# Optimization experiments

Hardware: AMD Instinct MI355X
Metric: run time of the kernel (lower is better)

Reference implementation:

```python
import math
import jax, jax.numpy as jnp
from jax import lax

D_MODEL = 1024
BATCH = 32
SEQ = 256
DEPTH = 4
DEC_BATCH = 8
DEC_SEQ = 4096
PAST_LEN = 256

GRID_W = 64
HEAD_DIM = 64
GQA_HEADS = 8
GQA_KV_HEADS = 2
GQA_GROUP = GQA_HEADS // GQA_KV_HEADS
GQA_WIDTH = GQA_HEADS * HEAD_DIM
CONV_WIDTH = D_MODEL // 4
DIFF_HEADS = 4
DIFF_QK_DIM = 32
DIFF_V_DIM = 2 * DIFF_QK_DIM
DIFF_WIDTH = DIFF_HEADS * DIFF_V_DIM
MIX_WIDTH = GQA_WIDTH + CONV_WIDTH + DIFF_WIDTH
IN_SIZES = (GQA_WIDTH, GQA_KV_HEADS * HEAD_DIM, GQA_KV_HEADS * HEAD_DIM,
            CONV_WIDTH, CONV_WIDTH, CONV_WIDTH,
            DIFF_HEADS * 2 * DIFF_QK_DIM, DIFF_HEADS * 2 * DIFF_QK_DIM, DIFF_WIDTH)
IN_WIDTH = sum(IN_SIZES)
D_FF = 2816
CONV_W = 3
Q_BLOCK = 128
ROPE_THETA = 10000.0
NORM_EPS = 1e-6
N_MOD = 6


def rms_norm(x, g):
    xf = x.astype(jnp.float32)
    y = xf * lax.rsqrt(jnp.mean(xf * xf, axis=-1, keepdims=True) + NORM_EPS)
    return (y * g.astype(jnp.float32)).astype(x.dtype)


def split_cols(z, sizes):
    out, s = [], 0
    for n in sizes:
        out.append(z[..., s:s + n])
        s += n
    return out


def dwconv3(x, w, b):
    t = x.shape[1]
    xp = jnp.pad(x, ((0, 0), (1, 1), (0, 0)))
    return xp[:, :t] * w[0] + xp[:, 1:t + 1] * w[1] + xp[:, 2:] * w[2] + b


def axial_rope_tables(n_rows, dim):
    row = jnp.repeat(jnp.arange(n_rows), GRID_W).astype(jnp.float32)
    col = jnp.tile(jnp.arange(GRID_W), n_rows).astype(jnp.float32)
    nf = dim // 4
    freqs = ROPE_THETA ** (-jnp.arange(nf, dtype=jnp.float32) / nf)
    ar = row[:, None] * freqs[None, :]
    ac = col[:, None] * freqs[None, :]
    ang = jnp.concatenate([ar, ar, ac, ac], axis=-1)
    return jnp.cos(ang), jnp.sin(ang)


def apply_rope(x, cos, sin):
    d = x.shape[-1]
    xr = x.reshape(*x.shape[:-1], 2, 2, d // 4)
    rot = jnp.stack([-xr[..., 1, :], xr[..., 0, :]], axis=-2).reshape(x.shape)
    bshape = (1, x.shape[1]) + (1,) * (x.ndim - 3) + (d,)
    return (x * cos.reshape(bshape) + rot * sin.reshape(bshape)).astype(x.dtype)


def over_query_blocks(fn, q):
    b, t = q.shape[:2]
    nb = t // Q_BLOCK
    qb = jnp.moveaxis(q.reshape(b, nb, Q_BLOCK, *q.shape[2:]), 1, 0)
    out = lax.map(fn, qb)
    return jnp.moveaxis(out, 0, 1).reshape(b, t, *out.shape[3:])


def gqa_attend(q, k, v):
    b, t = q.shape[:2]
    q5 = q.reshape(b, t, GQA_KV_HEADS, GQA_GROUP, HEAD_DIM)
    scale = HEAD_DIM ** -0.5

    def blk(qb):
        s = jnp.einsum('bqkgd,bskd->bkgqs', qb, k).astype(jnp.float32) * scale
        p = jax.nn.softmax(s, axis=-1).astype(v.dtype)
        return jnp.einsum('bkgqs,bskd->bqkgd', p, v)

    return over_query_blocks(blk, q5).reshape(b, t, GQA_WIDTH)


def diff_attend(q, k, v, lam):
    scale = DIFF_QK_DIM ** -0.5

    def blk(qb):
        s = jnp.einsum('bqhcd,bshcd->bhcqs', qb, k).astype(jnp.float32) * scale
        p = jax.nn.softmax(s, axis=-1)
        a = (p[:, :, 0] - lam * p[:, :, 1]).astype(v.dtype)
        return jnp.einsum('bhqs,bshd->bqhd', a, v)

    return over_query_blocks(blk, q)


def trunk_layer(x, cond, lam_init, rope, ctx, w_mod, b_mod, norm1_g, w_in, gqa_qn_g, gqa_kn_g,
                conv_w, conv_b, diff_qn_g, diff_kn_g, diff_lambda, diff_subln_g, w_out,
                norm2_g, ffn_up, ffn_conv_w, ffn_conv_b, ffn_down):
    b, t = x.shape[:2]
    mods = (jax.nn.silu(cond) @ w_mod + b_mod).reshape(cond.shape[0], 1, N_MOD, D_MODEL)
    sh1, sc1, g1, sh2, sc2, g2 = [mods[:, :, i] for i in range(N_MOD)]

    h = rms_norm(x, norm1_g) * (1 + sc1) + sh1
    z = h @ w_in
    qg, kg, vg, cb, cc, cu, qd, kd, vd = split_cols(z, IN_SIZES)
    qg = rms_norm(qg.reshape(b, t, GQA_HEADS, HEAD_DIM), gqa_qn_g)
    kg = rms_norm(kg.reshape(b, t, GQA_KV_HEADS, HEAD_DIM), gqa_kn_g)
    vg = vg.reshape(b, t, GQA_KV_HEADS, HEAD_DIM)
    qd = rms_norm(qd.reshape(b, t, DIFF_HEADS, 2, DIFF_QK_DIM), diff_qn_g)
    kd = rms_norm(kd.reshape(b, t, DIFF_HEADS, 2, DIFF_QK_DIM), diff_kn_g)
    vd = vd.reshape(b, t, DIFF_HEADS, DIFF_V_DIM)
    own = (kg, vg, kd, vd)

    if rope is None:
        kg_all, vg_all, kd_all, vd_all = kg, vg, kd, vd
    else:
        cos64, sin64, cos32, sin32 = rope
        qg = apply_rope(qg, cos64, sin64)
        qd = apply_rope(qd, cos32, sin32)
        ck_g, cv_g, ck_d, cv_d = ctx
        kg_all = jnp.concatenate([apply_rope(kg, cos64, sin64), ck_g.astype(kg.dtype)], axis=1)
        vg_all = jnp.concatenate([vg, cv_g.astype(vg.dtype)], axis=1)
        kd_all = jnp.concatenate([apply_rope(kd, cos32, sin32), ck_d.astype(kd.dtype)], axis=1)
        vd_all = jnp.concatenate([vd, cv_d.astype(vd.dtype)], axis=1)

    o_g = gqa_attend(qg, kg_all, vg_all)
    o_c = cb * dwconv3(cc * cu, conv_w, conv_b)
    lf = diff_lambda.astype(jnp.float32)
    lam = jnp.exp(jnp.sum(lf[0] * lf[1])) - jnp.exp(jnp.sum(lf[2] * lf[3])) + lam_init
    o_d = diff_attend(qd, kd_all, vd_all, lam)
    o_d = (rms_norm(o_d, diff_subln_g) * (1.0 - lam_init)).reshape(b, t, DIFF_WIDTH)
    x = x + g1 * (jnp.concatenate([o_g, o_c, o_d], axis=-1) @ w_out)

    h = rms_norm(x, norm2_g) * (1 + sc2) + sh2
    a, u = jnp.split(h @ ffn_up, 2, axis=-1)
    f = jax.nn.silu(dwconv3(a, ffn_conv_w, ffn_conv_b)) * u
    x = x + g2 * (f @ ffn_down)
    return x, own


def setup_inputs(seed: int = 0) -> dict:
    key = jax.random.key(seed)
    ks = jax.random.split(key, 32)
    f32 = jnp.float32
    nrm = lambda k, shape, s: jax.random.normal(k, shape, f32) * s
    return {
        'x_prompt': nrm(ks[0], (BATCH, SEQ, D_MODEL), 1.0),
        'x_sample': nrm(ks[1], (DEC_BATCH, DEC_SEQ, D_MODEL), 1.0),
        'cache_gqa_k': nrm(ks[2], (DEC_BATCH, DEPTH, PAST_LEN, GQA_KV_HEADS, HEAD_DIM), 1.0),
        'cache_gqa_v': nrm(ks[3], (DEC_BATCH, DEPTH, PAST_LEN, GQA_KV_HEADS, HEAD_DIM), 1.0),
        'cache_diff_k': nrm(ks[4], (DEC_BATCH, DEPTH, PAST_LEN, DIFF_HEADS, 2, DIFF_QK_DIM), 1.0),
        'cache_diff_v': nrm(ks[5], (DEC_BATCH, DEPTH, PAST_LEN, DIFF_HEADS, DIFF_V_DIM), 1.0),
        'c': nrm(ks[6], (DEC_BATCH, D_MODEL), 1.0),
        'c_ctx': nrm(ks[7], (D_MODEL,), 1.0),
        'w_mod': nrm(ks[8], (DEPTH, D_MODEL, N_MOD * D_MODEL), 0.5 * D_MODEL ** -0.5),
        'b_mod': nrm(ks[9], (DEPTH, N_MOD * D_MODEL), 0.01),
        'norm1_g': 1.0 + nrm(ks[10], (DEPTH, D_MODEL), 0.02),
        'w_in': nrm(ks[11], (DEPTH, D_MODEL, IN_WIDTH), D_MODEL ** -0.5),
        'gqa_qn_g': 1.0 + nrm(ks[12], (DEPTH, HEAD_DIM), 0.02),
        'gqa_kn_g': 1.0 + nrm(ks[13], (DEPTH, HEAD_DIM), 0.02),
        'conv_w': nrm(ks[14], (DEPTH, CONV_W, CONV_WIDTH), CONV_W ** -0.5),
        'conv_b': nrm(ks[15], (DEPTH, CONV_WIDTH), 0.01),
        'diff_qn_g': 1.0 + nrm(ks[16], (DEPTH, DIFF_QK_DIM), 0.02),
        'diff_kn_g': 1.0 + nrm(ks[17], (DEPTH, DIFF_QK_DIM), 0.02),
        'diff_lambda': nrm(ks[18], (DEPTH, 4, DIFF_QK_DIM), 0.1),
        'diff_subln_g': 1.0 + nrm(ks[19], (DEPTH, DIFF_V_DIM), 0.02),
        'w_out': nrm(ks[20], (DEPTH, MIX_WIDTH, D_MODEL), MIX_WIDTH ** -0.5),
        'norm2_g': 1.0 + nrm(ks[21], (DEPTH, D_MODEL), 0.02),
        'ffn_up': nrm(ks[22], (DEPTH, D_MODEL, 2 * D_FF), D_MODEL ** -0.5),
        'ffn_conv_w': nrm(ks[23], (DEPTH, CONV_W, D_FF), CONV_W ** -0.5),
        'ffn_conv_b': nrm(ks[24], (DEPTH, D_FF), 0.01),
        'ffn_down': nrm(ks[25], (DEPTH, D_FF, D_MODEL), D_FF ** -0.5),
    }


def reference(x_prompt, x_sample, cache_gqa_k, cache_gqa_v, cache_diff_k, cache_diff_v, c, c_ctx,
              w_mod, b_mod, norm1_g, w_in, gqa_qn_g, gqa_kn_g, conv_w, conv_b, diff_qn_g,
              diff_kn_g, diff_lambda, diff_subln_g, w_out, norm2_g, ffn_up, ffn_conv_w,
              ffn_conv_b, ffn_down):
    def layer_weights(l):
        return (w_mod[l], b_mod[l], norm1_g[l], w_in[l], gqa_qn_g[l], gqa_kn_g[l], conv_w[l],
                conv_b[l], diff_qn_g[l], diff_kn_g[l], diff_lambda[l], diff_subln_g[l], w_out[l],
                norm2_g[l], ffn_up[l], ffn_conv_w[l], ffn_conv_b[l], ffn_down[l])

    xp = x_prompt
    cond_ctx = c_ctx[None, :]
    ks_g, vs_g, ks_d, vs_d = [], [], [], []
    for l in range(DEPTH):
        lam_init = 0.8 - 0.6 * math.exp(-0.3 * l)
        xp, (kg, vg, kd, vd) = trunk_layer(xp, cond_ctx, lam_init, None, None, *layer_weights(l))
        ks_g.append(kg)
        vs_g.append(vg)
        ks_d.append(kd)
        vs_d.append(vd)
    new_gqa_k = jnp.stack(ks_g, axis=1)
    new_gqa_v = jnp.stack(vs_g, axis=1)
    new_diff_k = jnp.stack(ks_d, axis=1)
    new_diff_v = jnp.stack(vs_d, axis=1)

    n_rows = x_sample.shape[1] // GRID_W
    cos64, sin64 = axial_rope_tables(n_rows, HEAD_DIM)
    cos32, sin32 = axial_rope_tables(n_rows, DIFF_QK_DIM)
    rope = (cos64, sin64, cos32, sin32)
    xs = x_sample
    for l in range(DEPTH):
        lam_init = 0.8 - 0.6 * math.exp(-0.3 * l)
        ctx = (cache_gqa_k[:, l], cache_gqa_v[:, l], cache_diff_k[:, l], cache_diff_v[:, l])
        xs, _ = trunk_layer(xs, c, lam_init, rope, ctx, *layer_weights(l))

    return (xp, xs, new_gqa_k, new_gqa_v, new_diff_k, new_diff_v)
```

## Files before the change

kernel.hip:

```cpp
#include <hip/hip_runtime.h>
#include <hip/hip_cooperative_groups.h>
#include <cstdio>
#include <cstdint>
#include <cmath>
namespace cg = cooperative_groups;

#define LAS __attribute__((address_space(3)))
#define GAS __attribute__((address_space(1)))
typedef unsigned short bf16_t;
typedef short bf16x8 __attribute__((ext_vector_type(8)));
typedef short s16x4 __attribute__((ext_vector_type(4)));
typedef float f32x4 __attribute__((ext_vector_type(4)));
typedef float f32x16 __attribute__((ext_vector_type(16)));
typedef unsigned u32x4 __attribute__((ext_vector_type(4)));
typedef unsigned u32x2 __attribute__((ext_vector_type(2)));
typedef float f32x2 __attribute__((ext_vector_type(2)));
typedef __bf16 bf16x2_t __attribute__((ext_vector_type(2)));

__device__ __forceinline__ unsigned cvtpk(float lo, float hi) { f32x2 v = {lo, hi}; bf16x2_t b = __builtin_convertvector(v, bf16x2_t); return __builtin_bit_cast(unsigned, b); }
__device__ __forceinline__ int opaque_tid() { int t = threadIdx.x; asm volatile("" : "+v"(t)); return t; }
__device__ __forceinline__ float bf2f(unsigned short u) { return __uint_as_float(((unsigned)u) << 16); }

constexpr int DM = 1024, DEPTH = 4, NCOND = 9;
constexpr int M_CTX = 8192, M_ALL = 40960, NTM = 160;
// ... 144 lines not shown
struct EpiRes {
    const float* xin_ctx; const float* xin_lat; float* xout; const float* gate;
    __device__ __forceinline__ void operator()(const Acc& acc, const pg8::Unit& u, int wr, int wc, int fr, int fq, LAS unsigned char*) const {
        const TileInfo ti(u.pm);
        const int col0 = u.pn * 256 + wc * 32 + 4 * fq;
        const float* gp = gate + ti.ci * 6144 + col0;
        f32x4 g4[2][2];
#pragma unroll
        for (int bj = 0; bj < 2; ++bj)
#pragma unroll
            for (int n = 0; n < 2; ++n) g4[bj][n] = *(const GAS f32x4*)(gp + bj * 128 + n * 16);
        const float* xin = ti.lat ? xin_lat + (size_t)(u.pm * 256 - M_CTX) * DM : xin_ctx + (size_t)(u.pm * 256) * DM;
        float* xo = xout + (size_t)(u.pm * 256) * DM;
#pragma unroll
        for (int ai = 0; ai < 2; ++ai) {
            f32x4 xv[4][2][2];
#pragma unroll
            for (int m = 0; m < 4; ++m) {
                const size_t off = (size_t)(ai * 128 + wr * 64 + m * 16 + fr) * DM + col0;
#pragma unroll
                for (int bj = 0; bj < 2; ++bj)
#pragma unroll
                    for (int n = 0; n < 2; ++n) xv[m][bj][n] = *(const GAS f32x4*)(xin + off + bj * 128 + n * 16);
            }
#pragma unroll
            for (int m = 0; m < 4; ++m) {
                const size_t off = (size_t)(ai * 128 + wr * 64 + m * 16 + fr) * DM + col0;
#pragma unroll
                for (int bj = 0; bj < 2; ++bj)
#pragma unroll
                    for (int n = 0; n < 2; ++n) *(GAS f32x4*)(xo + off + bj * 128 + n * 16) = xv[m][bj][n] + g4[bj][n] * acc[ai][bj][m][n];
            }
            __builtin_amdgcn_sched_group_barrier(0x020, 16, 0);
            asm volatile("" ::: "memory");
            __builtin_amdgcn_sched_barrier(0);
        }
    }
};

struct EpiIn {
    int layer;
    const float *qn_g, *kn_g, *dqn_g, *dkn_g;
    const float *r64c, *r64s, *r32c, *r32s;
    bf16_t *QG, *QD, *KG, *VG, *KD, *VD, *CB, *PB;
    float* out;
    __device__ __forceinline__ void operator()(const Acc& acc, const pg8::Unit& u, int wr, int wc, int fr, int fq, LAS unsigned char*) const {
        const TileInfo ti(u.pm);
        const int pn = u.pn;
        const int rbase = wr * 64 + fr;
        if (pn < 2 || (pn == 2 && wc < 2)) {
            const bool isq = pn < 2;
            const float* gsrc = (isq ? qn_g : kn_g) + 4 * fq;
            const int head = isq ? 4 * pn + wc : wc;
#pragma unroll
            for (int ai = 0; ai < 2; ++ai)
#pragma unroll
                for (int m = 0; m < 4; ++m) {
                    const int rt = ai * 128 + m * 16 + rbase; const int t = ti.t0 + rt;
                    float ss = 0.f;
#pragma unroll
                    for (int bj = 0; bj < 2; ++bj)
#pragma unroll
                        for (int n = 0; n < 2; ++n) { const f32x4 v = acc[ai][bj][m][n]; ss += (v[0] * v[0] + v[1] * v[1]) + (v[2] * v[2] + v[3] * v[3]); }
                    ss += __shfl_xor(ss, 16); ss += __shfl_xor(ss, 32);
                    const float rstd = rsqrtf(ss * (1.f / 64.f) + EPS);
                    bf16_t* dst = isq ? QG + ((size_t)u.pm * 256 + rt) * 512 + head * 64 + 4 * fq : KG + ((ti.R * 2 + (long)head * ti.S + t) * 64) + 4 * fq;
                    float* o = out + OUT_GK + ((size_t)(ti.seq * 4 + layer) * 256 + t) * 128 + head * 64 + 4 * fq;
#pragma unroll
                    for (int bj = 0; bj < 2; ++bj) {
                        f32x4 y0 = acc[ai][bj][m][0] * rstd * *(const GAS f32x4*)(gsrc + 32 * bj), y1 = acc[ai][bj][m][1] * rstd * *(const GAS f32x4*)(gsrc + 32 * bj + 16);
                        if (!isq && !ti.lat) { *(GAS f32x4*)(o + 32 * bj) = y0; *(GAS f32x4*)(o + 32 * bj + 16) = y1; }
                        if (ti.lat) {
                            const int pos = bj ? (t & 63) : (t >> 6);
                            const f32x4 c4 = *(const GAS f32x4*)(r64c + pos * 16 + 4 * fq), s4 = *(const GAS f32x4*)(r64s + pos * 16 + 4 * fq);
                            const f32x4 o0 = y0 * c4 - y1 * s4, o1 = y1 * c4 + y0 * s4; y0 = o0; y1 = o1;
                        }
                        if (isq) { y0 = y0 * QSCALE_G; y1 = y1 * QSCALE_G; }
                        u32x2 w0, w1; w0.x = cvtpk(y0[0], y0[1]); w0.y = cvtpk(y0[2], y0[3]); w1.x = cvtpk(y1[0], y1[1]); w1.y = cvtpk(y1[2], y1[3]);
                        *(GAS u32x2*)(dst + 32 * bj) = w0; *(GAS u32x2*)(dst + 32 * bj + 16) = w1;
                    }
                    asm volatile("" ::: "memory");
                }
        } else if (pn == 2) {
            const int head = wc - 2;
#pragma unroll
            for (int ai = 0; ai < 2; ++ai)
#pragma unroll
                for (int m = 0; m < 4; ++m) {
                    const int rt = ai * 128 + m * 16 + rbase; const int t = ti.t0 + rt;
                    if (!ti.lat) {
                        float* o = out + OUT_GV + ((size_t)(ti.seq * 4 + layer) * 256 + t) * 128 + head * 64 + 4 * fq;
#pragma unroll
                        for (int bj = 0; bj < 2; ++bj)
#pragma unroll
                            for (int n = 0; n < 2; ++n) *(GAS f32x4*)(o + 32 * bj + 16 * n) = acc[ai][bj][m][n];
                    }
                    bf16_t* vp = VG + ((ti.R * 2 + (long)head * ti.S + t) * 64) + 4 * fq;
#pragma unroll
                    for (int bj = 0; bj < 2; ++bj)
#pragma unroll
                        for (int n = 0; n < 2; ++n) { const f32x4 v = acc[ai][bj][m][n]; u32x2 w; w.x = cvtpk(v[0], v[1]); w.y = cvtpk(v[2], v[3]); *(GAS u32x2*)(vp + 32 * bj + 16 * n) = w; }
                }
        } else if (pn == 3) {
#pragma unroll
            for (int ai = 0; ai < 2; ++ai)
#pragma unroll
                for (int m = 0; m < 4; ++m) {
                    const size_t grow = (size_t)u.pm * 256 + ai * 128 + m * 16 + rbase;
                    bf16_t* p = CB + grow * 256 + 32 * wc + 8 * fq;
#pragma unroll
                    for (int bj = 0; bj < 2; ++bj) { const f32x4 a = acc[ai][bj][m][0], b = acc[ai][bj][m][1]; u32x4 w; w.x = cvtpk(a[0], a[1]); w.y = cvtpk(a[2], a[3]); w.z = cvtpk(b[0], b[1]); w.w = cvtpk(b[2], b[3]); *(GAS u32x4*)(p + 128 * bj) = w; }
                }
        } else if (pn < 6) {
#pragma unroll
            for (int ai = 0; ai < 2; ++ai)
#pragma unroll
                for (int m = 0; m < 4; ++m) {
                    const size_t grow = (size_t)u.pm * 256 + ai * 128 + m * 16 + rbase;
                    bf16_t* p = PB + grow * 256 + 128 * (pn - 4) + 32 * wc + 8 * fq;
                    const f32x4 a = acc[ai][0][m][0] * acc[ai][1][m][0], b = acc[ai][0][m][1] * acc[ai][1][m][1];
                    u32x4 w; w.x = cvtpk(a[0], a[1]); w.y = cvtpk(a[2], a[3]); w.z = cvtpk(b[0], b[1]); w.w = cvtpk(b[2], b[3]); *(GAS u32x4*)p = w;
                }
        } else if (pn < 8) {
            const bool isq = pn == 6;
            const float* gsrc = isq ? dqn_g : dkn_g;
            const int a_ax = fq >> 1, ib = 4 * (fq & 1);
            const float* gp = gsrc + 16 * a_ax + ib;
            const int head = wc;
#pragma unroll
            for (int ai = 0; ai < 2; ++ai)
#pragma unroll
                for (int m = 0; m < 4; ++m) {
                    const int rt = ai * 128 + m * 16 + rbase; const int t = ti.t0 + rt; const size_t grow = (size_t)u.pm * 256 + rt;
#pragma unroll
                    for (int bj = 0; bj < 2; ++bj) {
                        float ss = 0.f;
#pragma unroll
                        for (int n = 0; n < 2; ++n) { const f32x4 v = acc[ai][bj][m][n]; ss += (v[0] * v[0] + v[1] * v[1]) + (v[2] * v[2] + v[3] * v[3]); }
                        ss += __shfl_xor(ss, 16); ss += __shfl_xor(ss, 32);
                        const float rstd = rsqrtf(ss * (1.f / 32.f) + EPS);
                        f32x4 y0 = acc[ai][bj][m][0] * rstd * *(const GAS f32x4*)gp, y1 = acc[ai][bj][m][1] * rstd * *(const GAS f32x4*)(gp + 8);
                        if (!isq && !ti.lat) {
                            float* o = out + OUT_DK + ((size_t)(ti.seq * 4 + layer) * 256 + t) * 256 + head * 64 + bj * 32 + 16 * a_ax + ib;
                            *(GAS f32x4*)(o) = y0; *(GAS f32x4*)(o + 8) = y1;
                        }
                        if (ti.lat) {
                            const int pos = a_ax ? (t & 63) : (t >> 6);
                            const f32x4 c4 = *(const GAS f32x4*)(r32c + pos * 8 + ib), s4 = *(const GAS f32x4*)(r32s + pos * 8 + ib);
                            const f32x4 o0 = y0 * c4 - y1 * s4, o1 = y1 * c4 + y0 * s4; y0 = o0; y1 = o1;
                        }
                        bf16_t* dst;
                        if (isq) { y0 = y0 * QSCALE_D; y1 = y1 * QSCALE_D; dst = QD + grow * 256 + head * 64 + bj * 32 + 16 * a_ax + ib; }
                        else dst = KD + ((ti.R * 8 + (long)(head * 2 + bj) * ti.S + t) * 32) + 16 * a_ax + ib;
                        u32x2 w0, w1; w0.x = cvtpk(y0[0], y0[1]); w0.y = cvtpk(y0[2], y0[3]); w1.x = cvtpk(y1[0], y1[1]); w1.y = cvtpk(y1[2], y1[3]);
                        *(GAS u32x2*)dst = w0; *(GAS u32x2*)(dst + 8) = w1;
                    }
                    asm volatile("" ::: "memory");
                }
        } else {
            const int head = wc;
#pragma unroll
            for (int ai = 0; ai < 2; ++ai)
#pragma unroll
                for (int m = 0; m < 4; ++m) {
                    const int rt = ai * 128 + m * 16 + rbase; const int t = ti.t0 + rt;
                    if (!ti.lat) {
                        float* o = out + OUT_DV + ((size_t)(ti.seq * 4 + layer) * 256 + t) * 256 + head * 64 + 8 * fq;
#pragma unroll
                        for (int bj = 0; bj < 2; ++bj) { *(GAS f32x4*)(o + 32 * bj) = acc[ai][bj][m][0]; *(GAS f32x4*)(o + 32 * bj + 4) = acc[ai][bj][m][1]; }
                    }
                    bf16_t* vp = VD + ((ti.R * 4 + (long)head * ti.S + t) * 64) + 8 * fq;
#pragma unroll
                    for (int bj = 0; bj < 2; ++bj) { const f32x4 a = acc[ai][bj][m][0], b = acc[ai][bj][m][1]; u32x4 w; w.x = cvtpk(a[0], a[1]); w.y = cvtpk(a[2], a[3]); w.z = cvtpk(b[0], b[1]); w.w = cvtpk(b[2], b[3]); *(GAS u32x4*)(vp + 32 * bj) = w; }
                }
        }
    }
};

__device__ __forceinline__ float dpp_ror1(float x) { return __int_as_float(__builtin_amdgcn_update_dpp(0, __float_as_int(x), 0x121, 0xf, 0xf, false)); }
__device__ __forceinline__ float dpp_ror15(float x) { return __int_as_float(__builtin_amdgcn_update_dpp(0, __float_as_int(x), 0x12F, 0xf, 0xf, false)); }
__device__ __forceinline__ float silu_f(float x) { return x * __builtin_amdgcn_rcpf(1.f + __builtin_amdgcn_exp2f(-x * LOG2E)); }
struct EpiUp {
    const float* cw; const float* cbias; bf16_t* F; float* EP; float* EA; float* EU;
    __device__ __forceinline__ void operator()(const Acc& acc, const pg8::Unit& u, int wr, int wc, int fr, int fq, LAS unsigned char* xlds) const {
        const TileInfo ti(u.pm);
        const int c0 = u.pn * 128 + wc * 32 + 8 * fq;
        LAS float* X = (LAS float*)xlds;
#pragma unroll
        for (int ai = 0; ai < 2; ++ai) {
            if (fr == 0) { LAS float* p = X + ((((ai * 2 + wr) * 4 + wc) * 2 + 0) * 4 + fq) * 8; *(LAS f32x4*)p = acc[ai][0][0][0]; *(LAS f32x4*)(p + 4) = acc[ai][0][0][1]; }
            if (fr == 15) { LAS float* p = X + ((((ai * 2 + wr) * 4 + wc) * 2 + 1) * 4 + fq) * 8; *(LAS f32x4*)p = acc[ai][0][3][0]; *(LAS f32x4*)(p + 4) = acc[ai][0][3][1]; }
        }
        asm volatile("s_waitcnt lgkmcnt(0)" ::: "memory"); __builtin_amdgcn_s_barrier(); asm volatile("" ::: "memory");
        f32x4 w0[2], w1[2], w2[2], bb[2];
#pragma unroll
        for (int n = 0; n < 2; ++n) { w0[n] = *(const GAS f32x4*)(cw + c0 + 4 * n); w1[n] = *(const GAS f32x4*)(cw + DFF + c0 + 4 * n); w2[n] = *(const GAS f32x4*)(cw + 2 * DFF + c0 + 4 * n); bb[n] = *(const GAS f32x4*)(cbias + c0 + 4 * n); }
        const bool has_prev = ti.lat && ti.t0 > 0, has_next = ti.lat && ti.t0 < 4096 - 256;
#pragma unroll
        for (int ai = 0; ai < 2; ++ai) {
            f32x4 pb[2] = {(f32x4){0.f, 0.f, 0.f, 0.f}, (f32x4){0.f, 0.f, 0.f, 0.f}}, nb[2] = {(f32x4){0.f, 0.f, 0.f, 0.f}, (f32x4){0.f, 0.f, 0.f, 0.f}};
            { const int seg = ai * 2 + wr;
              if (seg > 0) { const int ps = seg - 1; LAS float* p = X + ((((ps >> 1) * 2 + (ps & 1)) * 4 + wc) * 2 + 1) * 32 + fq * 8; pb[0] = *(LAS f32x4*)p; pb[1] = *(LAS f32x4*)(p + 4); }
              if (seg < 3) { const int ns = seg + 1; LAS float* p = X + ((((ns >> 1) * 2 + (ns & 1)) * 4 + wc) * 2 + 0) * 32 + fq * 8; nb[0] = *(LAS f32x4*)p; nb[1] = *(LAS f32x4*)(p + 4); } }
#pragma unroll
            for (int m = 0; m < 4; ++m) {
                const int rt = ai * 128 + wr * 64 + m * 16 + fr; const size_t grow = (size_t)u.pm * 256 + rt;
                f32x4 fo[2], cv[2];
#pragma unroll
                for (int n = 0; n < 2; ++n) {
                    const f32x4 a = acc[ai][0][m][n];
                    const f32x4 up = (m > 0) ? acc[ai][0][m > 0 ? m - 1 : 0][n] : pb[n];
// ... 413 lines not shown
#pragma unroll
    for (int r = 0; r < 16; ++r) {
        const float v0 = scr[r * 64] - A.lam * ob[0][r], v1 = scr[(16 + r) * 64] - A.lam * ob[1][r];
        ob[0][r] = v0; ob[1][r] = v1; ss[r] = v0 * v0 + v1 * v1;
    }
#pragma unroll
    for (int o = 1; o < 32; o <<= 1)
#pragma unroll
        for (int r = 0; r < 16; ++r) ss[r] += __shfl_xor(ss[r], o);
    const float g0 = A.subln_g[r32], g1 = A.subln_g[32 + r32], sc = 1.f - A.lam_init;
#pragma unroll
    for (int r = 0; r < 16; ++r) { const float rstd = rsqrtf(ss[r] * (1.f / 64.f) + EPS) * sc; ob[0][r] *= rstd * g0; ob[1][r] *= rstd * g1; }
    attn64::stage_store(ob, (abf*)(A.MIX + (grow0 + 32 * wave) * 1024 + 768 + 64 * hd), 1024, lds_generic, wave, lane, r32, h);
}

__device__ __forceinline__ void attn_phase(const AttnArgs& A, LAS char* lds, char* lds_generic, int G) {
    for (int u = blockIdx.x; u < 1920; u += G) {
        if (u < 512) { const int b = u & 7, r = u >> 3; attn_diff_unit(A, lds, lds_generic, 1, b, r >> 4, r & 15); }
        else if (u < 1536) { const int v = u - 512, b = v & 7, r = v >> 3; attn_gqa_unit(A, lds, lds_generic, 1, b, r & 7, r >> 3); }
        else if (u < 1664) { const int w = u - 1536; attn_diff_unit(A, lds, lds_generic, 0, w >> 2, w & 3, 0); }
        else { const int w = u - 1664; attn_gqa_unit(A, lds, lds_generic, 0, w >> 3, w & 7, 0); }
    }
    const int tid_c = opaque_tid();
    for (int idx = blockIdx.x * 512 + tid_c; idx < M_ALL * 32; idx += G * 512) {
        const int row = idx >> 5, c8 = (idx & 31) * 8;
        int t, S; if (row < M_CTX) { t = row & 255; S = 256; } else { t = (row - M_CTX) & 4095; S = 4096; }
        const u32x4 z = {0, 0, 0, 0};
        const u32x4 pc = *(const GAS u32x4*)(A.PB + (size_t)row * 256 + c8);
        const u32x4 pp = t > 0 ? *(const GAS u32x4*)(A.PB + (size_t)(row - 1) * 256 + c8) : z;
        const u32x4 pn = t < S - 1 ? *(const GAS u32x4*)(A.PB + (size_t)(row + 1) * 256 + c8) : z;
        const u32x4 cb = *(const GAS u32x4*)(A.CB + (size_t)row * 256 + c8);
        float res[8];
#pragma unroll
        for (int j = 0; j < 8; ++j) {
            const int sh = (j & 1) * 16;
            const float a = __uint_as_float(((pp[j >> 1] >> sh) & 0xffffu) << 16), b = __uint_as_float(((pc[j >> 1] >> sh) & 0xffffu) << 16), c = __uint_as_float(((pn[j >> 1] >> sh) & 0xffffu) << 16);
            const float g = __uint_as_float(((cb[j >> 1] >> sh) & 0xffffu) << 16);
            const int cc = c8 + j;
            res[j] = g * (A.conv_w[cc] * a + A.conv_w[256 + cc] * b + A.conv_w[512 + cc] * c + A.conv_b[cc]);
        }
        u32x4 w; w.x = cvtpk(res[0], res[1]); w.y = cvtpk(res[2], res[3]); w.z = cvtpk(res[4], res[5]); w.w = cvtpk(res[6], res[7]);
        *(GAS u32x4*)(A.MIX + (size_t)row * 1024 + 512 + c8) = w;
    }
}

__device__ __forceinline__ int sigma_map(int type, int i) {
    if (type == 1) return 8 * ((i >> 2) & 3) + 4 * (i >> 4) + (i & 3);
    if (type == 2) return 16 * ((i >> 3) & 1) + 8 * (i >> 4) + (i & 7);
    return i;
}
__device__ __forceinline__ void in_group(int g, int& Lbase, int& type) {
    const int pn = g >> 3, bj = (g >> 2) & 1, wc = g & 3;
    if (pn < 2) { Lbase = 64 * (4 * pn + wc) + 32 * bj; type = 0; }
    else if (pn == 2) { Lbase = (wc < 2 ? 512 + 64 * wc : 640 + 64 * (wc - 2)) + 32 * bj; type = 0; }
    else if (pn == 3) { Lbase = 768 + 128 * bj + 32 * wc; type = 1; }
    else if (pn < 6) { Lbase = 1024 + 256 * bj + 128 * (pn - 4) + 32 * wc; type = 1; }
    else if (pn < 8) { Lbase = (pn == 6 ? 1536 : 1792) + 64 * wc + 32 * bj; type = 2; }
    else { Lbase = 2048 + 64 * wc + 32 * bj; type = 1; }
}
__device__ __forceinline__ void transpose_item(const float* W, int K, int N, bf16_t* WT, int k0, int nphys0, int Lbase, int type, LAS float* scr, int lane) {
#pragma unroll 8
    for (int i = 0; i < 32; ++i) { const int kk = 2 * i + (lane >> 5); scr[kk * 33 + (lane & 31)] = ((const GAS float*)W)[(size_t)(k0 + kk) * N + Lbase + (lane & 31)]; }
    asm volatile("s_waitcnt lgkmcnt(0)" ::: "memory");
    const int c = lane & 7;
#pragma unroll
    for (int j = 0; j < 4; ++j) { const int n = (lane >> 3) + 8 * j; const LAS float* s = scr + (8 * c) * 33 + sigma_map(type, n);
        u32x4 o; o.x = cvtpk(s[0 * 33], s[1 * 33]); o.y = cvtpk(s[2 * 33], s[3 * 33]); o.z = cvtpk(s[4 * 33], s[5 * 33]); o.w = cvtpk(s[6 * 33], s[7 * 33]);
        *(GAS u32x4*)(WT + (size_t)(nphys0 + n) * K + k0 + 8 * c) = o; }
    asm volatile("s_waitcnt lgkmcnt(0)" ::: "memory");
}

struct Params {
    const float *x_prompt, *x_sample, *cache_gk, *cache_gv, *cache_dk, *cache_dv, *c, *c_ctx;
    const float *w_mod, *b_mod, *norm1_g, *w_in, *gqa_qn_g, *gqa_kn_g, *conv_w, *conv_b, *diff_qn_g, *diff_kn_g, *diff_lambda, *diff_subln_g, *w_out, *norm2_g, *ffn_up, *ffn_conv_w, *ffn_conv_b, *ffn_down;
    float* out; unsigned char* ws;
    float lam_init[4];
    int ph_lo, ph_hi;
};

__device__ __forceinline__ void prologue(const Params& P, LAS unsigned char* lds, int G) {
    const int tid = opaque_tid(), lane = tid & 63, wave = __builtin_amdgcn_readfirstlane(tid >> 6);
    float* MODS = (float*)(P.ws + WS_MODS); float* MISC = (float*)(P.ws + WS_MISC);
    if ((int)blockIdx.x < 384) {
        LAS float* sc = (LAS float*)lds;
        LAS float* part = (LAS float*)(lds + 49152);
        for (int i = tid; i < NCOND * 1024; i += 512) { const int ci = i >> 10, k = i & 1023; const float v = ci == 0 ? P.c_ctx[k] : P.c[(ci - 1) * 1024 + k]; sc[k * 12 + ci] = v / (1.f + __expf(-v)); }
        __syncthreads();
        for (int it = blockIdx.x; it < 384; it += G) {
            const int l = it / 96, col = (it % 96) * 64 + lane;
            const float* w = P.w_mod + (size_t)l * 1024 * 6144 + col;
            float acc[NCOND];
#pragma unroll
            for (int ci = 0; ci < NCOND; ++ci) acc[ci] = 0.f;
#pragma unroll 8
            for (int kk = 0; kk < 128; ++kk) { const int k = wave * 128 + kk; const float wv = ((const GAS float*)w)[(size_t)k * 6144];
                const f32x4 s0 = *(LAS f32x4*)(sc + k * 12), s1 = *(LAS f32x4*)(sc + k * 12 + 4); const float s8 = sc[k * 12 + 8];
                acc[0] += s0[0] * wv; acc[1] += s0[1] * wv; acc[2] += s0[2] * wv; acc[3] += s0[3] * wv; acc[4] += s1[0] * wv; acc[5] += s1[1] * wv; acc[6] += s1[2] * wv; acc[7] += s1[3] * wv; acc[8] += s8 * wv; }
#pragma unroll
            for (int ci = 0; ci < NCOND; ++ci) part[(wave * NCOND + ci) * 64 + lane] = acc[ci];
            __syncthreads();
            for (int i = tid; i < NCOND * 64; i += 512) { const int ci = i >> 6, cc = i & 63; float s = 0.f;
#pragma unroll
                for (int w8 = 0; w8 < 8; ++w8) s += part[(w8 * NCOND + ci) * 64 + cc];
                const int j = (it % 96) * 64 + cc; MODS[((size_t)l * NCOND + ci) * 6144 + j] = s + P.b_mod[l * 6144 + j]; }
            __syncthreads();
        }
    }
// ... 10 lines not shown
    for (int it = gw; it < DEPTH * I_L; it += NGW) {
        const int l = it / I_L; int r = it % I_L;
        if (r < I_IN) { const int kb = r / 72, g = r % 72; int Lb, ty; in_group(g, Lb, ty);
            transpose_item(P.w_in + (size_t)l * 1024 * INW, 1024, INW, (bf16_t*)(P.ws + WS_WIN) + (size_t)l * INW * 1024, kb * 64, g * 32, Lb, ty, scr, lane); continue; }
        r -= I_IN;
        if (r < I_OUT) { const int kb = r / 32, g = r % 32;
            transpose_item(P.w_out + (size_t)l * 1024 * 1024, 1024, 1024, (bf16_t*)(P.ws + WS_WOUT) + (size_t)l * 1024 * 1024, kb * 64, g * 32, g * 32, 0, scr, lane); continue; }
        r -= I_OUT;
        if (r < I_UP) { const int kb = r / 176, g = r % 176; const int pn = g >> 3, bj = (g >> 2) & 1, wc = g & 3;
            transpose_item(P.ffn_up + (size_t)l * 1024 * UPW, 1024, UPW, (bf16_t*)(P.ws + WS_WUP) + (size_t)l * UPW * 1024, kb * 64, g * 32, bj * DFF + 128 * pn + 32 * wc, 1, scr, lane); continue; }
        r -= I_UP;
        { const int kb = r / 32, g = r % 32;
            transpose_item(P.ffn_down + (size_t)l * DFF * 1024, DFF, 1024, (bf16_t*)(P.ws + WS_WDN) + (size_t)l * 1024 * DFF, kb * 64, g * 32, g * 32, 0, scr, lane); }
    }
}

__device__ __forceinline__ void norm_phase(const float* xin_ctx, const float* xin_lat, const float* ng, const float* mods_l  , int sh_idx, bf16_t* XN, int G) {
    const int tid_ = opaque_tid(); const int lane = tid_ & 63, wave = __builtin_amdgcn_readfirstlane(tid_ >> 6);
    const int nw = G * 8, gw = blockIdx.x * 8 + wave;
    const int per = (M_ALL + nw - 1) / nw;
    const int r0 = gw * per, r1 = min(r0 + per, M_ALL);
    int cur_ci = -1; f32x4 Aa[4], Bb[4];
    f32x4 v[4], vn[4];
    if (r0 < r1) { const float* xr = r0 < M_CTX ? xin_ctx + (size_t)r0 * DM : xin_lat + (size_t)(r0 - M_CTX) * DM;
#pragma unroll
        for (int j = 0; j < 4; ++j) vn[j] = *(const GAS f32x4*)(xr + 4 * lane + 256 * j); }
    for (int row = r0; row < r1; ++row) {
#pragma unroll
        for (int j = 0; j < 4; ++j) v[j] = vn[j];
        if (row + 1 < r1) { const int rn = row + 1; const float* xr = rn < M_CTX ? xin_ctx + (size_t)rn * DM : xin_lat + (size_t)(rn - M_CTX) * DM;
#pragma unroll
            for (int j = 0; j < 4; ++j) vn[j] = *(const GAS f32x4*)(xr + 4 * lane + 256 * j); }
        const int ci = row < M_CTX ? 0 : 1 + ((row - M_CTX) >> 12);
        if (ci != cur_ci) { cur_ci = ci; const float* sh = mods_l + ci * 6144 + sh_idx * 1024; const float* sc = sh + 1024;
#pragma unroll
            for (int j = 0; j < 4; ++j) { const int c = 4 * lane + 256 * j; const f32x4 g4 = *(const GAS f32x4*)(ng + c), s4 = *(const GAS f32x4*)(sc + c); Aa[j] = g4 * (1.f + s4); Bb[j] = *(const GAS f32x4*)(sh + c); } }
        float s = 0.f;
#pragma unroll
        for (int j = 0; j < 4; ++j) s += (v[j][0] * v[j][0] + v[j][1] * v[j][1]) + (v[j][2] * v[j][2] + v[j][3] * v[j][3]);
#pragma unroll
        for (int o = 1; o < 64; o <<= 1) s += __shfl_xor(s, o);
        const float rstd = rsqrtf(s * (1.f / DM) + EPS);
#pragma unroll
        for (int j = 0; j < 4; ++j) { const f32x4 y = v[j] * rstd * Aa[j] + Bb[j]; u32x2 w; w.x = cvtpk(y[0], y[1]); w.y = cvtpk(y[2], y[3]); *(GAS u32x2*)(XN + (size_t)row * DM + 4 * lane + 256 * j) = w; }
    }
}

__device__ __forceinline__ void cache_phase(const Params& P, int l, int G) {
    bf16_t* KG = (bf16_t*)(P.ws + WS_KG); bf16_t* VG = (bf16_t*)(P.ws + WS_VG); bf16_t* KD = (bf16_t*)(P.ws + WS_KD); bf16_t* VD = (bf16_t*)(P.ws + WS_VD);
    const int tid_ = opaque_tid();
    for (int i = blockIdx.x * 512 + tid_; i < 65536; i += G * 512) {
        const int d4 = (i & 15) * 4, kvh = (i >> 4) & 1, p = (i >> 5) & 255, b = i >> 13;
        const size_t src = ((((size_t)b * 4 + l) * 256 + p) * 2 + kvh) * 64 + d4;
        const size_t dst = (((8192L + (long)SLAT * b) * 2 + (long)kvh * SLAT + 4096 + p) * 64) + d4;
        const f32x4 k = *(const GAS f32x4*)(P.cache_gk + src), v = *(const GAS f32x4*)(P.cache_gv + src);
        u32x2 wk, wv; wk.x = cvtpk(k[0], k[1]); wk.y = cvtpk(k[2], k[3]); wv.x = cvtpk(v[0], v[1]); wv.y = cvtpk(v[2], v[3]);
        *(GAS u32x2*)(KG + dst) = wk; *(GAS u32x2*)(VG + dst) = wv;
    }
    for (int i = blockIdx.x * 512 + tid_; i < 131072; i += G * 512) {
        { const int d4 = (i & 7) * 4, hc = (i >> 3) & 7, p = (i >> 6) & 255, b = i >> 14;
          const size_t src = ((((size_t)b * 4 + l) * 256 + p) * 8 + hc) * 32 + d4;
          const size_t dst = (((8192L + (long)SLAT * b) * 8 + (long)hc * SLAT + 4096 + p) * 32) + d4;
          const f32x4 k = *(const GAS f32x4*)(P.cache_dk + src); u32x2 w; w.x = cvtpk(k[0], k[1]); w.y = cvtpk(k[2], k[3]); *(GAS u32x2*)(KD + dst) = w; }
        { const int d4 = (i & 15) * 4, hh = (i >> 4) & 3, p = (i >> 6) & 255, b = i >> 14;
          const size_t src = ((((size_t)b * 4 + l) * 256 + p) * 4 + hh) * 64 + d4;
          const size_t dst = (((8192L + (long)SLAT * b) * 4 + (long)hh * SLAT + 4096 + p) * 64) + d4;
          const f32x4 v = *(const GAS f32x4*)(P.cache_dv + src); u32x2 w; w.x = cvtpk(v[0], v[1]); w.y = cvtpk(v[2], v[3]); *(GAS u32x2*)(VD + dst) = w; }
    }
}

__device__ __forceinline__ void fixup_phase(const float* cw, bf16_t* F, const float* EP, const float* EA, const float* EU, int G) {
    const int tid_ = opaque_tid();
    for (int i = blockIdx.x * 512 + tid_; i < 128 * 2 * DFF; i += G * 512) {
        const int c = i % DFF, e = (i / DFF) & 1, pm = 32 + i / (2 * DFF); const int j = (pm - 32) & 15;
        if (e == 0 ? j == 0 : j == 15) continue;
        const size_t eo = ((size_t)pm * 2 + e) * DFF + c;
        float conv;
        if (e == 0) conv = EP[eo] + cw[c] * EA[((size_t)(pm - 1) * 2 + 1) * DFF + c];
        else conv = EP[eo] + cw[2 * DFF + c] * EA[((size_t)(pm + 1) * 2 + 0) * DFF + c];
        const float f = silu_f(conv) * EU[eo];
        const size_t row = (size_t)pm * 256 + (e ? 255 : 0);
        F[row * DFF + c] = (bf16_t)(cvtpk(f, 0.f) & 0xffffu);
    }
}


#define XB_TMO      128
#define XB_XCNT(j)  (256  + 64 * (j))
#define XB_XSUB(j)  (1280 + 64 * (j))
#define XB_XGEN(j)  (2304 + 64 * (j))
#define XB_TOP      3328
#define XB_TOPGEN   3392
#define XCD_BAR_WORDS 3456
#define XB_SPIN_CAP (1u << 22)
__device__ __forceinline__ unsigned xb_ld(unsigned* p)              { return __hip_atomic_load(p, __ATOMIC_RELAXED, __HIP_MEMORY_SCOPE_AGENT); }
__device__ __forceinline__ unsigned xb_add(unsigned* p, unsigned v) { return __hip_atomic_fetch_add(p, v, __ATOMIC_RELAXED, __HIP_MEMORY_SCOPE_AGENT); }
__device__ __forceinline__ unsigned xb_xcc_id() { return (unsigned)__builtin_amdgcn_s_getreg((3 << 11) | 20) & 0xFu; }
#define XB_SPIN(cond, bar) do { unsigned _sp = 0; while (cond) { __builtin_amdgcn_s_sleep(1); \
    if ((++_sp & 255u) == 0u) { if (xb_ld(&(bar)[XB_TMO])) break; if (_sp > XB_SPIN_CAP) { atomicAdd(&(bar)[XB_TMO], 1u); break; } } } } while (0)
struct XcdBarrier { unsigned* bar; unsigned x; volatile LAS unsigned* st; };
__device__ __forceinline__ XcdBarrier xcd_barrier_post(unsigned* bar, volatile LAS unsigned* st) {
    XcdBarrier b; b.bar = bar; b.x = xb_xcc_id(); b.st = st;
    if (threadIdx.x == 0) (void)xb_add(&bar[XB_XCNT(b.x)], 1u);
    return b;
}
__device__ __forceinline__ void xcd_barrier_complete(unsigned* bar, unsigned x, unsigned& nloc, unsigned& nx) {
    const unsigned G = gridDim.x * gridDim.y * gridDim.z;
    unsigned sum, cnt, mine, sp = 0u;
    for (;;) {
        sum = 0u; cnt = 0u; mine = 0u;
#pragma unroll
        for (unsigned j = 0; j < 16; ++j) { const unsigned c = xb_ld(&bar[XB_XCNT(j)]); sum += c; cnt += (c > 0u) ? 1u : 0u; mine = (j == x) ? c : mine; }
        if (sum == G) break;
        __builtin_amdgcn_s_sleep(1);
        if ((++sp & 255u) == 0u) { if (xb_ld(&bar[XB_TMO])) break; if (sp > XB_SPIN_CAP) { atomicAdd(&bar[XB_TMO], 1u); break; } }
// ... 139 lines not shown
```

Measured before the change: 7.631 ms.

## Store Q/K/V in head-dim-permuted layout with 16-byte writes and hoisted rope loads

After: 7.604 ms. No clear change (-0.3%).

```diff
diff --git a/kernel.hip b/kernel.hip
--- a/kernel.hip
+++ b/kernel.hip
@@ -220,35 +220,57 @@
             const bool isq = pn < 2;
             const float* gsrc = (isq ? qn_g : kn_g) + 4 * fq;
             const int head = isq ? 4 * pn + wc : wc;
+            f32x4 g4[2][2], rc[2], rs[2];
+#pragma unroll
+            for (int bj = 0; bj < 2; ++bj)
+#pragma unroll
+                for (int n = 0; n < 2; ++n) g4[bj][n] = *(const GAS f32x4*)(gsrc + 32 * bj + 16 * n);
+#pragma unroll
+            for (int ai = 0; ai < 2; ++ai) { const int pos = (ti.t0 >> 6) + 2 * ai + wr; rc[ai] = *(const GAS f32x4*)(r64c + pos * 16 + 4 * fq); rs[ai] = *(const GAS f32x4*)(r64s + pos * 16 + 4 * fq); }
+            float ss[8];
 #pragma unroll
             for (int ai = 0; ai < 2; ++ai)
 #pragma unroll
-                for (int m = 0; m < 4; ++m) {
-                    const int rt = ai * 128 + m * 16 + rbase; const int t = ti.t0 + rt;
-                    float ss = 0.f;
+                for (int m = 0; m < 4; ++m) { float t_ = 0.f;
 #pragma unroll
                     for (int bj = 0; bj < 2; ++bj)
 #pragma unroll
-                        for (int n = 0; n < 2; ++n) { const f32x4 v = acc[ai][bj][m][n]; ss += (v[0] * v[0] + v[1] * v[1]) + (v[2] * v[2] + v[3] * v[3]); }
-                    ss += __shfl_xor(ss, 16); ss += __shfl_xor(ss, 32);
-                    const float rstd = rsqrtf(ss * (1.f / 64.f) + EPS);
-                    bf16_t* dst = isq ? QG + ((size_t)u.pm * 256 + rt) * 512 + head * 64 + 4 * fq : KG + ((ti.R * 2 + (long)head * ti.S + t) * 64) + 4 * fq;
-                    float* o = out + OUT_GK + ((size_t)(ti.seq * 4 + layer) * 256 + t) * 128 + head * 64 + 4 * fq;
-#pragma unroll
-                    for (int bj = 0; bj < 2; ++bj) {
-                        f32x4 y0 = acc[ai][bj][m][0] * rstd * *(const GAS f32x4*)(gsrc + 32 * bj), y1 = acc[ai][bj][m][1] * rstd * *(const GAS f32x4*)(gsrc + 32 * bj + 16);
-                        if (!isq && !ti.lat) { *(GAS f32x4*)(o + 32 * bj) = y0; *(GAS f32x4*)(o + 32 * bj + 16) = y1; }
-                        if (ti.lat) {
-                            const int pos = bj ? (t & 63) : (t >> 6);
-                            const f32x4 c4 = *(const GAS f32x4*)(r64c + pos * 16 + 4 * fq), s4 = *(const GAS f32x4*)(r64s + pos * 16 + 4 * fq);
-                            const f32x4 o0 = y0 * c4 - y1 * s4, o1 = y1 * c4 + y0 * s4; y0 = o0; y1 = o1;
+                        for (int n = 0; n < 2; ++n) { const f32x4 v = acc[ai][bj][m][n]; t_ += (v[0] * v[0] + v[1] * v[1]) + (v[2] * v[2] + v[3] * v[3]); }
+                    ss[ai * 4 + m] = t_; }
+#pragma unroll
+            for (int i = 0; i < 8; ++i) ss[i] += __shfl_xor(ss[i], 16);
+#pragma unroll
+            for (int i = 0; i < 8; ++i) ss[i] += __shfl_xor(ss[i], 32);
+#pragma unroll
+            for (int mh = 0; mh < 2; ++mh) {
+                f32x4 cc[2], cs[2];
+#pragma unroll
+                for (int mm = 0; mm < 2; ++mm) { const int pos = 16 * (2 * mh + mm) + fr; cc[mm] = *(const GAS f32x4*)(r64c + pos * 16 + 4 * fq); cs[mm] = *(const GAS f32x4*)(r64s + pos * 16 + 4 * fq); }
+                if (mh == 0) __builtin_amdgcn_sched_group_barrier(0x020, 12, 0); else __builtin_amdgcn_sched_group_barrier(0x020, 4, 0);
+#pragma unroll
+                for (int mm = 0; mm < 2; ++mm)
+#pragma unroll
+                    for (int ai = 0; ai < 2; ++ai) {
+                        const int m = 2 * mh + mm;
+                        const int rt = ai * 128 + m * 16 + rbase; const int t = ti.t0 + rt;
+                        const float rstd = rsqrtf(ss[ai * 4 + m] * (1.f / 64.f) + EPS);
+                        bf16_t* dst = isq ? QG + ((size_t)u.pm * 256 + rt) * 512 + head * 64 + 8 * fq : KG + ((ti.R * 2 + (long)head * ti.S + t) * 64) + 8 * fq;
+                        float* o = out + OUT_GK + ((size_t)(ti.seq * 4 + layer) * 256 + t) * 128 + head * 64 + 4 * fq;
+#pragma unroll
+                        for (int bj = 0; bj < 2; ++bj) {
+                            f32x4 y0 = acc[ai][bj][m][0] * rstd * g4[bj][0], y1 = acc[ai][bj][m][1] * rstd * g4[bj][1];
+                            if (!isq && !ti.lat) { *(GAS f32x4*)(o + 32 * bj) = y0; *(GAS f32x4*)(o + 32 * bj + 16) = y1; }
+                            if (ti.lat) {
+                                const f32x4 c4 = bj ? cc[mm] : rc[ai], s4 = bj ? cs[mm] : rs[ai];
+                                const f32x4 o0 = y0 * c4 - y1 * s4, o1 = y1 * c4 + y0 * s4; y0 = o0; y1 = o1;
+                            }
+                            if (isq) { y0 = y0 * QSCALE_G; y1 = y1 * QSCALE_G; }
+                            u32x4 w; w.x = cvtpk(y0[0], y0[1]); w.y = cvtpk(y0[2], y0[3]); w.z = cvtpk(y1[0], y1[1]); w.w = cvtpk(y1[2], y1[3]);
+                            *(GAS u32x4*)(dst + 32 * bj) = w;
                         }
-                        if (isq) { y0 = y0 * QSCALE_G; y1 = y1 * QSCALE_G; }
-                        u32x2 w0, w1; w0.x = cvtpk(y0[0], y0[1]); w0.y = cvtpk(y0[2], y0[3]); w1.x = cvtpk(y1[0], y1[1]); w1.y = cvtpk(y1[2], y1[3]);
-                        *(GAS u32x2*)(dst + 32 * bj) = w0; *(GAS u32x2*)(dst + 32 * bj + 16) = w1;
                     }
-                    asm volatile("" ::: "memory");
-                }
+                asm volatile("" ::: "memory"); __builtin_amdgcn_sched_barrier(0);
+            }
         } else if (pn == 2) {
             const int head = wc - 2;
 #pragma unroll
@@ -257,17 +279,13 @@
                 for (int m = 0; m < 4; ++m) {
                     const int rt = ai * 128 + m * 16 + rbase; const int t = ti.t0 + rt;
                     if (!ti.lat) {
-                        float* o = out + OUT_GV + ((size_t)(ti.seq * 4 + layer) * 256 + t) * 128 + head * 64 + 4 * fq;
-#pragma unroll
-                        for (int bj = 0; bj < 2; ++bj)
-#pragma unroll
-                            for (int n = 0; n < 2; ++n) *(GAS f32x4*)(o + 32 * bj + 16 * n) = acc[ai][bj][m][n];
+                        float* o = out + OUT_GV + ((size_t)(ti.seq * 4 + layer) * 256 + t) * 128 + head * 64 + 8 * fq;
+#pragma unroll
+                        for (int bj = 0; bj < 2; ++bj) { *(GAS f32x4*)(o + 32 * bj) = acc[ai][bj][m][0]; *(GAS f32x4*)(o + 32 * bj + 4) = acc[ai][bj][m][1]; }
                     }
-                    bf16_t* vp = VG + ((ti.R * 2 + (long)head * ti.S + t) * 64) + 4 * fq;
-#pragma unroll
-                    for (int bj = 0; bj < 2; ++bj)
-#pragma unroll
-                        for (int n = 0; n < 2; ++n) { const f32x4 v = acc[ai][bj][m][n]; u32x2 w; w.x = cvtpk(v[0], v[1]); w.y = cvtpk(v[2], v[3]); *(GAS u32x2*)(vp + 32 * bj + 16 * n) = w; }
+                    bf16_t* vp = VG + ((ti.R * 2 + (long)head * ti.S + t) * 64) + 8 * fq;
+#pragma unroll
+                    for (int bj = 0; bj < 2; ++bj) { const f32x4 a = acc[ai][bj][m][0], b = acc[ai][bj][m][1]; u32x4 w; w.x = cvtpk(a[0], a[1]); w.y = cvtpk(a[2], a[3]); w.z = cvtpk(b[0], b[1]); w.w = cvtpk(b[2], b[3]); *(GAS u32x4*)(vp + 32 * bj) = w; }
                 }
         } else if (pn == 3) {
 #pragma unroll
@@ -295,36 +313,47 @@
             const int a_ax = fq >> 1, ib = 4 * (fq & 1);
             const float* gp = gsrc + 16 * a_ax + ib;
             const int head = wc;
-#pragma unroll
-            for (int ai = 0; ai < 2; ++ai)
+            const f32x4 g0 = *(const GAS f32x4*)gp, g1 = *(const GAS f32x4*)(gp + 8);
+            f32x4 tc[4], ts[4];
+#pragma unroll
+            for (int j = 0; j < 4; ++j) { const int pos = a_ax ? (16 * j + fr) : ((ti.t0 >> 6) + 2 * (j & 1) + wr); tc[j] = *(const GAS f32x4*)(r32c + pos * 8 + ib); ts[j] = *(const GAS f32x4*)(r32s + pos * 8 + ib); }
+            __builtin_amdgcn_sched_group_barrier(0x020, 10, 0);
+#pragma unroll
+            for (int ai = 0; ai < 2; ++ai) {
+                float ss[4][2];
+#pragma unroll
+                for (int m = 0; m < 4; ++m)
+#pragma unroll
+                    for (int bj = 0; bj < 2; ++bj) { float t_ = 0.f;
+#pragma unroll
+                        for (int n = 0; n < 2; ++n) { const f32x4 v = acc[ai][bj][m][n]; t_ += (v[0] * v[0] + v[1] * v[1]) + (v[2] * v[2] + v[3] * v[3]); }
+                        ss[m][bj] = t_; }
+#pragma unroll
+                for (int i = 0; i < 4; ++i) { ss[i][0] += __shfl_xor(ss[i][0], 16); ss[i][1] += __shfl_xor(ss[i][1], 16); }
+#pragma unroll
+                for (int i = 0; i < 4; ++i) { ss[i][0] += __shfl_xor(ss[i][0], 32); ss[i][1] += __shfl_xor(ss[i][1], 32); }
 #pragma unroll
                 for (int m = 0; m < 4; ++m) {
                     const int rt = ai * 128 + m * 16 + rbase; const int t = ti.t0 + rt; const size_t grow = (size_t)u.pm * 256 + rt;
+                    const f32x4 c4 = a_ax ? tc[m] : tc[ai], s4 = a_ax ? ts[m] : ts[ai];
 #pragma unroll
                     for (int bj = 0; bj < 2; ++bj) {
-                        float ss = 0.f;
-#pragma unroll
-                        for (int n = 0; n < 2; ++n) { const f32x4 v = acc[ai][bj][m][n]; ss += (v[0] * v[0] + v[1] * v[1]) + (v[2] * v[2] + v[3] * v[3]); }
-                        ss += __shfl_xor(ss, 16); ss += __shfl_xor(ss, 32);
-                        const float rstd = rsqrtf(ss * (1.f / 32.f) + EPS);
-                        f32x4 y0 = acc[ai][bj][m][0] * rstd * *(const GAS f32x4*)gp, y1 = acc[ai][bj][m][1] * rstd * *(const GAS f32x4*)(gp + 8);
+                        const float rstd = rsqrtf(ss[m][bj] * (1.f / 32.f) + EPS);
+                        f32x4 y0 = acc[ai][bj][m][0] * rstd * g0, y1 = acc[ai][bj][m][1] * rstd * g1;
                         if (!isq && !ti.lat) {
                             float* o = out + OUT_DK + ((size_t)(ti.seq * 4 + layer) * 256 + t) * 256 + head * 64 + bj * 32 + 16 * a_ax + ib;
                             *(GAS f32x4*)(o) = y0; *(GAS f32x4*)(o + 8) = y1;
                         }
-                        if (ti.lat) {
-                            const int pos = a_ax ? (t & 63) : (t >> 6);
-                            const f32x4 c4 = *(const GAS f32x4*)(r32c + pos * 8 + ib), s4 = *(const GAS f32x4*)(r32s + pos * 8 + ib);
-                            const f32x4 o0 = y0 * c4 - y1 * s4, o1 = y1 * c4 + y0 * s4; y0 = o0; y1 = o1;
-                        }
+                        if (ti.lat) { const f32x4 o0 = y0 * c4 - y1 * s4, o1 = y1 * c4 + y0 * s4; y0 = o0; y1 = o1; }
                         bf16_t* dst;
-                        if (isq) { y0 = y0 * QSCALE_D; y1 = y1 * QSCALE_D; dst = QD + grow * 256 + head * 64 + bj * 32 + 16 * a_ax + ib; }
-                        else dst = KD + ((ti.R * 8 + (long)(head * 2 + bj) * ti.S + t) * 32) + 16 * a_ax + ib;
-                        u32x2 w0, w1; w0.x = cvtpk(y0[0], y0[1]); w0.y = cvtpk(y0[2], y0[3]); w1.x = cvtpk(y1[0], y1[1]); w1.y = cvtpk(y1[2], y1[3]);
-                        *(GAS u32x2*)dst = w0; *(GAS u32x2*)(dst + 8) = w1;
+                        if (isq) { y0 = y0 * QSCALE_D; y1 = y1 * QSCALE_D; dst = QD + grow * 256 + head * 64 + bj * 32 + 16 * a_ax + 2 * ib; }
+                        else dst = KD + ((ti.R * 8 + (long)(head * 2 + bj) * ti.S + t) * 32) + 16 * a_ax + 2 * ib;
+                        u32x4 w; w.x = cvtpk(y0[0], y0[1]); w.y = cvtpk(y0[2], y0[3]); w.z = cvtpk(y1[0], y1[1]); w.w = cvtpk(y1[2], y1[3]);
+                        *(GAS u32x4*)dst = w;
                     }
-                    asm volatile("" ::: "memory");
                 }
+                asm volatile("" ::: "memory"); __builtin_amdgcn_sched_barrier(0);
+            }
         } else {
             const int head = wc;
 #pragma unroll
@@ -844,7 +873,7 @@
 __device__ __forceinline__ void in_group(int g, int& Lbase, int& type) {
     const int pn = g >> 3, bj = (g >> 2) & 1, wc = g & 3;
     if (pn < 2) { Lbase = 64 * (4 * pn + wc) + 32 * bj; type = 0; }
-    else if (pn == 2) { Lbase = (wc < 2 ? 512 + 64 * wc : 640 + 64 * (wc - 2)) + 32 * bj; type = 0; }
+    else if (pn == 2) { Lbase = (wc < 2 ? 512 + 64 * wc : 640 + 64 * (wc - 2)) + 32 * bj; type = wc < 2 ? 0 : 1; }
     else if (pn == 3) { Lbase = 768 + 128 * bj + 32 * wc; type = 1; }
     else if (pn < 6) { Lbase = 1024 + 256 * bj + 128 * (pn - 4) + 32 * wc; type = 1; }
     else if (pn < 8) { Lbase = (pn == 6 ? 1536 : 1792) + 64 * wc + 32 * bj; type = 2; }
@@ -961,15 +990,16 @@
     for (int i = blockIdx.x * 512 + tid_; i < 65536; i += G * 512) {
         const int d4 = (i & 15) * 4, kvh = (i >> 4) & 1, p = (i >> 5) & 255, b = i >> 13;
         const size_t src = ((((size_t)b * 4 + l) * 256 + p) * 2 + kvh) * 64 + d4;
-        const size_t dst = (((8192L + (long)SLAT * b) * 2 + (long)kvh * SLAT + 4096 + p) * 64) + d4;
+        const size_t dst = (((8192L + (long)SLAT * b) * 2 + (long)kvh * SLAT + 4096 + p) * 64);
+        const int pk4 = (d4 & 32) | ((d4 & 12) << 1) | ((d4 & 16) >> 2);
         const f32x4 k = *(const GAS f32x4*)(P.cache_gk + src), v = *(const GAS f32x4*)(P.cache_gv + src);
         u32x2 wk, wv; wk.x = cvtpk(k[0], k[1]); wk.y = cvtpk(k[2], k[3]); wv.x = cvtpk(v[0], v[1]); wv.y = cvtpk(v[2], v[3]);
-        *(GAS u32x2*)(KG + dst) = wk; *(GAS u32x2*)(VG + dst) = wv;
+        *(GAS u32x2*)(KG + dst + pk4) = wk; *(GAS u32x2*)(VG + dst + d4) = wv;
     }
     for (int i = blockIdx.x * 512 + tid_; i < 131072; i += G * 512) {
         { const int d4 = (i & 7) * 4, hc = (i >> 3) & 7, p = (i >> 6) & 255, b = i >> 14;
           const size_t src = ((((size_t)b * 4 + l) * 256 + p) * 8 + hc) * 32 + d4;
-          const size_t dst = (((8192L + (long)SLAT * b) * 8 + (long)hc * SLAT + 4096 + p) * 32) + d4;
+          const size_t dst = (((8192L + (long)SLAT * b) * 8 + (long)hc * SLAT + 4096 + p) * 32) + ((d4 & 16) | ((d4 & 4) << 1) | ((d4 & 8) >> 1));
           const f32x4 k = *(const GAS f32x4*)(P.cache_dk + src); u32x2 w; w.x = cvtpk(k[0], k[1]); w.y = cvtpk(k[2], k[3]); *(GAS u32x2*)(KD + dst) = w; }
         { const int d4 = (i & 15) * 4, hh = (i >> 4) & 3, p = (i >> 6) & 255, b = i >> 14;
           const size_t src = ((((size_t)b * 4 + l) * 256 + p) * 4 + hh) * 64 + d4;
```
